# Optimization experiments

Hardware: AMD Instinct MI355X
Metric: run time of the kernel (lower is better)

## Reference

```python
"""Hybrid autoregressive decoder trunk (YOCO-style dual path), 4 layers.

Layers 0..DEPTH//2-1 (self-decoder): S5 complex-diagonal state-space mixer + squared-ReLU MLP.
After the last S5 layer (including its MLP) one shared K/V (both differential branches) is
projected from the residual stream; layers DEPTH//2..DEPTH-1 (cross-decoder) run causal
differential attention against that single K/V with their own query projections.
A single T5 relative-position bias table (32 buckets x heads) is shared by all attention layers.
Every sub-layer uses sandwich RMSNorm (pre and post); the post-norm output is added to the residual.

Input  x: (BATCH, SEQ, D_MODEL) float32
Output  : (BATCH, SEQ, D_MODEL)
"""
import math
import jax, jax.numpy as jnp
from jax import lax

D_MODEL = 1024
BATCH = 4
SEQ = 8192
DEPTH = 4

N_SSM_LAYERS = DEPTH // 2
N_ATTN_LAYERS = DEPTH - N_SSM_LAYERS
SSM_GROUP = 16
SSM_GROUPS = D_MODEL // SSM_GROUP
SSM_STATE = 64
DT_MIN = 1e-3
DT_MAX = 1e-1
HEAD_DIM = 64
V_DIM = 2 * HEAD_DIM
N_HEADS = D_MODEL // (2 * HEAD_DIM)
QK_WIDTH = N_HEADS * 2 * HEAD_DIM
V_WIDTH = N_HEADS * V_DIM
D_FF = 4 * D_MODEL
NUM_BUCKETS = 32
MAX_DISTANCE = 128
Q_BLOCK = 128
NORM_EPS = 1e-6
NEG_INF = -1e30


def _rms_norm(x, gain):
    xf = x.astype(jnp.float32)
    y = xf * lax.rsqrt(jnp.mean(xf * xf, axis=-1, keepdims=True) + NORM_EPS)
    return (y * gain.astype(jnp.float32)).astype(x.dtype)


def _sq_relu_mlp(h, w_up, w_down):
    a = jax.nn.relu(h @ w_up)
    return (a * a) @ w_down


def _complex_linear_combine(left, right):
    a_re1, a_im1, b_re1, b_im1 = left
    a_re2, a_im2, b_re2, b_im2 = right
    a_re = a_re1 * a_re2 - a_im1 * a_im2
    a_im = a_re1 * a_im2 + a_im1 * a_re2
    b_re = a_re2 * b_re1 - a_im2 * b_im1 + b_re2
    b_im = a_re2 * b_im1 + a_im2 * b_re1 + b_im2
    return (a_re, a_im, b_re, b_im)


def _s5_mixer(h, w_in, a_re, a_im, log_dt, b_re, b_im, c_re, c_im, d_skip, w_glu):
    bsz, seqlen, _ = h.shape
    u = (h @ w_in).astype(jnp.float32).reshape(bsz, seqlen, SSM_GROUPS, SSM_GROUP)
    dt = jnp.exp(log_dt.astype(jnp.float32))[:, None]
    lr = a_re.astype(jnp.float32)
    li = a_im.astype(jnp.float32)
    mag = jnp.exp(lr * dt)
    ab_re = mag * jnp.cos(li * dt)
    ab_im = mag * jnp.sin(li * dt)
    den = lr * lr + li * li
    coef_re = ((ab_re - 1.0) * lr + ab_im * li) / den
    coef_im = (ab_im * lr - (ab_re - 1.0) * li) / den
    br = b_re.astype(jnp.float32)
    bi = b_im.astype(jnp.float32)
    bb_re = coef_re[..., None] * br - coef_im[..., None] * bi
    bb_im = coef_re[..., None] * bi + coef_im[..., None] * br
    bu_re = jnp.einsum('blgc,gpc->blgp', u, bb_re)
    bu_im = jnp.einsum('blgc,gpc->blgp', u, bb_im)
    a_seq_re = jnp.broadcast_to(ab_re, (1, seqlen, SSM_GROUPS, SSM_STATE))
    a_seq_im = jnp.broadcast_to(ab_im, (1, seqlen, SSM_GROUPS, SSM_STATE))
    _, _, s_re, s_im = lax.associative_scan(
        _complex_linear_combine, (a_seq_re, a_seq_im, bu_re, bu_im), axis=1)
    y = (jnp.einsum('blgp,gcp->blgc', s_re, c_re.astype(jnp.float32))
         - jnp.einsum('blgp,gcp->blgc', s_im, c_im.astype(jnp.float32)))
    y = y + d_skip.astype(jnp.float32).reshape(SSM_GROUPS, SSM_GROUP) * u
    y = jax.nn.gelu(y.reshape(bsz, seqlen, D_MODEL)).astype(h.dtype)
    val, gate = jnp.split(y @ w_glu, 2, axis=-1)
    return val * jax.nn.sigmoid(gate)


def _shared_kv(x, kv_norm, w_kv):
    bsz, seqlen, _ = x.shape
    kv = _rms_norm(x, kv_norm) @ w_kv
    k = kv[..., :QK_WIDTH].reshape(bsz, seqlen, N_HEADS, 2, HEAD_DIM)
    v = kv[..., QK_WIDTH:].reshape(bsz, seqlen, N_HEADS, V_DIM)
    k1 = jnp.transpose(k[..., 0, :], (0, 2, 1, 3))
    k2 = jnp.transpose(k[..., 1, :], (0, 2, 1, 3))
    v = jnp.transpose(v, (0, 2, 1, 3))
    return k1, k2, v


def _t5_bucket(rel):
    n = jnp.maximum(rel, 0)
    max_exact = NUM_BUCKETS // 2
    large = max_exact + (jnp.log(jnp.maximum(n, max_exact).astype(jnp.float32) / max_exact)
                         / math.log(MAX_DISTANCE / max_exact)
                         * (NUM_BUCKETS - max_exact)).astype(jnp.int32)
    large = jnp.minimum(large, NUM_BUCKETS - 1)
    return jnp.where(n < max_exact, n, large)


def _block_probs(q, k, bias, causal, scale):
    s = jnp.einsum('bhqd,bhkd->bhqk', q, k).astype(jnp.float32) * scale + bias
    return jax.nn.softmax(jnp.where(causal, s, NEG_INF), axis=-1)


def _diff_attention_mixer(h, k1, k2, v, w_q, lq1, lk1, lq2, lk2, head_norm, w_o,
                          rel_bias, lam_init):
    bsz, seqlen, _ = h.shape
    q = (h @ w_q).reshape(bsz, seqlen, N_HEADS, 2, HEAD_DIM)
    q1 = jnp.transpose(q[..., 0, :], (0, 2, 1, 3))
    q2 = jnp.transpose(q[..., 1, :], (0, 2, 1, 3))
    lam = (jnp.exp(jnp.sum(lq1.astype(jnp.float32) * lk1.astype(jnp.float32)))
           - jnp.exp(jnp.sum(lq2.astype(jnp.float32) * lk2.astype(jnp.float32)))
           + lam_init)
    scale = HEAD_DIM ** -0.5
    table = rel_bias.astype(jnp.float32)
    blocks = []
    for start in range(0, seqlen, Q_BLOCK):
        end = start + Q_BLOCK
        rel = jnp.arange(start, end)[:, None] - jnp.arange(end)[None, :]
        causal = rel >= 0
        bias = jnp.transpose(table[_t5_bucket(rel)], (2, 0, 1))
        p1 = _block_probs(q1[:, :, start:end], k1[:, :, :end], bias, causal, scale)
        p2 = _block_probs(q2[:, :, start:end], k2[:, :, :end], bias, causal, scale)
        w = p1 - lam * p2
        blocks.append(jnp.einsum('bhqk,bhkv->bhqv', w, v[:, :, :end].astype(jnp.float32)))
    o = jnp.concatenate(blocks, axis=2)
    o = o * lax.rsqrt(jnp.mean(o * o, axis=-1, keepdims=True) + NORM_EPS)
    o = o * head_norm.astype(jnp.float32) * (1.0 - lam_init)
    o = jnp.transpose(o, (0, 2, 1, 3)).reshape(bsz, seqlen, V_WIDTH).astype(h.dtype)
    return o @ w_o


def setup_inputs(seed: int = 0) -> dict:
    key = jax.random.key(seed)
    ks = jax.random.split(key, 32)
    f32 = jnp.float32

    def nrm(k, shape, scale):
        return jax.random.normal(k, shape, f32) * scale

    def gain(k, shape):
        return 1.0 + nrm(k, shape, 0.05)

    na, nb = N_SSM_LAYERS, N_ATTN_LAYERS
    x = nrm(ks[0], (BATCH, SEQ, D_MODEL), 1.0)
    norm_mixer_pre = gain(ks[1], (DEPTH, D_MODEL))
    norm_mixer_post = gain(ks[2], (DEPTH, D_MODEL))
    norm_mlp_pre = gain(ks[3], (DEPTH, D_MODEL))
    norm_mlp_post = gain(ks[4], (DEPTH, D_MODEL))
    mlp_w_up = nrm(ks[5], (DEPTH, D_MODEL, D_FF), D_MODEL ** -0.5)
    mlp_w_down = nrm(ks[6], (DEPTH, D_FF, D_MODEL), D_FF ** -0.5)
    ssm_w_in = nrm(ks[7], (na, D_MODEL, D_MODEL), D_MODEL ** -0.5)
    ssm_a_re = -0.5 + nrm(ks[8], (na, SSM_GROUPS, SSM_STATE), 0.01)
    ssm_a_im = (math.pi * jnp.arange(SSM_STATE, dtype=f32))[None, None, :] \
        + nrm(ks[9], (na, SSM_GROUPS, SSM_STATE), 0.01)
    ssm_log_dt = jax.random.uniform(ks[10], (na, SSM_GROUPS), f32,
                                    minval=math.log(DT_MIN), maxval=math.log(DT_MAX))
    ssm_b_re = nrm(ks[11], (na, SSM_GROUPS, SSM_STATE, SSM_GROUP), SSM_GROUP ** -0.5)
    ssm_b_im = nrm(ks[12], (na, SSM_GROUPS, SSM_STATE, SSM_GROUP), SSM_GROUP ** -0.5)
    ssm_c_re = nrm(ks[13], (na, SSM_GROUPS, SSM_GROUP, SSM_STATE), SSM_STATE ** -0.5)
    ssm_c_im = nrm(ks[14], (na, SSM_GROUPS, SSM_GROUP, SSM_STATE), SSM_STATE ** -0.5)
    ssm_d = nrm(ks[15], (na, D_MODEL), 1.0)
    ssm_w_glu = nrm(ks[16], (na, D_MODEL, 2 * D_MODEL), D_MODEL ** -0.5)
    kv_norm = gain(ks[17], (D_MODEL,))
    w_kv = nrm(ks[18], (D_MODEL, QK_WIDTH + V_WIDTH), D_MODEL ** -0.5)
    attn_w_q = nrm(ks[19], (nb, D_MODEL, QK_WIDTH), D_MODEL ** -0.5)
    attn_lambda_q1 = nrm(ks[20], (nb, HEAD_DIM), 0.1)
    attn_lambda_k1 = nrm(ks[21], (nb, HEAD_DIM), 0.1)
    attn_lambda_q2 = nrm(ks[22], (nb, HEAD_DIM), 0.1)
    attn_lambda_k2 = nrm(ks[23], (nb, HEAD_DIM), 0.1)
    attn_head_norm = gain(ks[24], (nb, V_DIM))
    attn_w_o = nrm(ks[25], (nb, V_WIDTH, D_MODEL), V_WIDTH ** -0.5)
    rel_bias = nrm(ks[26], (NUM_BUCKETS, N_HEADS), 0.3)
    return {"x": x,
            "norm_mixer_pre": norm_mixer_pre, "norm_mixer_post": norm_mixer_post,
            "norm_mlp_pre": norm_mlp_pre, "norm_mlp_post": norm_mlp_post,
            "mlp_w_up": mlp_w_up, "mlp_w_down": mlp_w_down,
            "ssm_w_in": ssm_w_in, "ssm_a_re": ssm_a_re, "ssm_a_im": ssm_a_im,
            "ssm_log_dt": ssm_log_dt, "ssm_b_re": ssm_b_re, "ssm_b_im": ssm_b_im,
            "ssm_c_re": ssm_c_re, "ssm_c_im": ssm_c_im, "ssm_d": ssm_d,
            "ssm_w_glu": ssm_w_glu,
            "kv_norm": kv_norm, "w_kv": w_kv,
            "attn_w_q": attn_w_q, "attn_lambda_q1": attn_lambda_q1,
            "attn_lambda_k1": attn_lambda_k1, "attn_lambda_q2": attn_lambda_q2,
            "attn_lambda_k2": attn_lambda_k2, "attn_head_norm": attn_head_norm,
            "attn_w_o": attn_w_o, "rel_bias": rel_bias}


def reference(x, norm_mixer_pre, norm_mixer_post, norm_mlp_pre, norm_mlp_post,
              mlp_w_up, mlp_w_down,
              ssm_w_in, ssm_a_re, ssm_a_im, ssm_log_dt, ssm_b_re, ssm_b_im,
              ssm_c_re, ssm_c_im, ssm_d, ssm_w_glu,
              kv_norm, w_kv,
              attn_w_q, attn_lambda_q1, attn_lambda_k1, attn_lambda_q2, attn_lambda_k2,
              attn_head_norm, attn_w_o, rel_bias):
    k1 = k2 = v = None
    for layer in range(DEPTH):
        h = _rms_norm(x, norm_mixer_pre[layer])
        if layer < N_SSM_LAYERS:
            i = layer
            mix = _s5_mixer(h, ssm_w_in[i], ssm_a_re[i], ssm_a_im[i], ssm_log_dt[i],
                            ssm_b_re[i], ssm_b_im[i], ssm_c_re[i], ssm_c_im[i],
                            ssm_d[i], ssm_w_glu[i])
        else:
            if layer == N_SSM_LAYERS:
                k1, k2, v = _shared_kv(x, kv_norm, w_kv)
            j = layer - N_SSM_LAYERS
            lam_init = 0.8 - 0.6 * math.exp(-0.3 * layer)
            mix = _diff_attention_mixer(h, k1, k2, v, attn_w_q[j],
                                        attn_lambda_q1[j], attn_lambda_k1[j],
                                        attn_lambda_q2[j], attn_lambda_k2[j],
                                        attn_head_norm[j], attn_w_o[j], rel_bias, lam_init)
        x = x + _rms_norm(mix, norm_mixer_post[layer])
        h = _rms_norm(x, norm_mlp_pre[layer])
        x = x + _rms_norm(_sq_relu_mlp(h, mlp_w_up[layer], mlp_w_down[layer]),
                          norm_mlp_post[layer])
    return x
```

## Files before the change

kernel.hip:

```cpp
#include <hip/hip_runtime.h>
#include <hip/hip_cooperative_groups.h>
#include <cstdio>
#include <cstdint>
namespace cg = cooperative_groups;

#define LAS __attribute__((address_space(3)))
typedef unsigned short bf16_t;
typedef short bf16x8 __attribute__((ext_vector_type(8)));
typedef float f32x4 __attribute__((ext_vector_type(4)));
typedef float f32x16 __attribute__((ext_vector_type(16)));
typedef unsigned u32x4 __attribute__((ext_vector_type(4)));
typedef unsigned u32x2 __attribute__((ext_vector_type(2)));

constexpr int TOK = 32768, DM = 1024, FF = 4096, SEQ = 8192;
constexpr int NG = 64, GS = 16, NP = 64;
constexpr int CL = 32;
constexpr int NCH = TOK / CL;
constexpr int UGP = CL * GS + 2 * NP;
constexpr float EPS = 1e-6f;
constexpr float LOG2E = 1.4426950408889634f;

constexpr size_t MiB = 1u << 20;
constexpr size_t WS_BIAS = 0;
constexpr size_t WS_SCAL = 4096;
constexpr size_t WS_LAML = 8192;
constexpr size_t WS_BAR = 131072;
constexpr size_t WS_UP23 = 1 * MiB;
constexpr size_t WS_DN23 = 17 * MiB;
constexpr size_t WS_KVW = 33 * MiB;
constexpr size_t WS_QW = 37 * MiB;
constexpr size_t WS_OW = 41 * MiB;
constexpr size_t WS_UP01 = 45 * MiB;
constexpr size_t WS_DN01 = 61 * MiB;
constexpr size_t WS_WIN = 77 * MiB;
constexpr size_t WS_GLU = 81 * MiB;
constexpr size_t WS_TM = 89 * MiB;
constexpr size_t WS_SIN = 169 * MiB;
constexpr size_t WS_K = 45 * MiB;
constexpr size_t WS_VT = 109 * MiB;
constexpr size_t WS_HM = 186 * MiB;
// ... 55 lines not shown
}

typedef f32x4 Acc[2][2][4][2];
__device__ __forceinline__ u32x4 pack8(const f32x4 v0, const f32x4 v1) { u32x4 w; w.x = cvt_pk_bf16(v0[0], v0[1]); w.y = cvt_pk_bf16(v0[2], v0[3]); w.z = cvt_pk_bf16(v1[0], v1[1]); w.w = cvt_pk_bf16(v1[2], v1[3]); return w; }

__device__ __forceinline__ void epilogue(const Job& jb, const Acc& acc, const Unit& u) {
    int t_ = threadIdx.x; asm volatile("" : "+v"(t_));
    const int wid_ = __builtin_amdgcn_readfirstlane(t_ >> 6), wr = wid_ >> 2, wc = wid_ & 3, fr = t_ & 15, fq = (t_ & 63) >> 4;
    const int row0 = u.pm * BM + wr * 64 + fr;
#ifdef EPI_MASK
    const int epi_ = ((1 << jb.epi) & EPI_MASK) ? jb.epi : 0;
#else
    const int epi_ = jb.epi;
#endif
    if (epi_ == EPI_STORE || epi_ == EPI_RELU2) {
        bf16_t* O = (bf16_t*)jb.O; const int col0 = u.pn * BM + wc * 32 + 8 * fq; const bool r2 = epi_ == EPI_RELU2; const float scale = jb.scale;
#pragma unroll
        for (int ai = 0; ai < 2; ++ai)
#pragma unroll
            for (int m = 0; m < 4; ++m) { bf16_t* rowp = O + (size_t)(row0 + ai * HALF + m * 16) * jb.ldc + col0;
#pragma unroll
                for (int bj = 0; bj < 2; ++bj) { f32x4 v0 = acc[ai][bj][m][0], v1 = acc[ai][bj][m][1];
                    if (r2) {
#pragma unroll
                        for (int e = 0; e < 4; ++e) { const float a = fmaxf(v0[e], 0.f), b = fmaxf(v1[e], 0.f); v0[e] = a * a; v1[e] = b * b; } }
                    v0 = v0 * scale; v1 = v1 * scale;
                    *(u32x4*)(rowp + bj * HALF) = pack8(v0, v1); } }
    } else if (epi_ == EPI_GLU) {
        bf16_t* O = (bf16_t*)jb.O; const int col0 = u.pn * HALF + wc * 32 + 8 * fq;
#pragma unroll
        for (int ai = 0; ai < 2; ++ai)
#pragma unroll
            for (int m = 0; m < 4; ++m) { bf16_t* rowp = O + (size_t)(row0 + ai * HALF + m * 16) * DM + col0;
                f32x4 o0, o1;
#pragma unroll
                for (int e = 0; e < 4; ++e) { o0[e] = acc[ai][0][m][0][e] * frcp(1.0f + fexp2(-acc[ai][1][m][0][e] * LOG2E)); o1[e] = acc[ai][0][m][1][e] * frcp(1.0f + fexp2(-acc[ai][1][m][1][e] * LOG2E)); }
                *(u32x4*)rowp = pack8(o0, o1); }
    } else if (epi_ == EPI_UG) {
        bf16_t* Ug = (bf16_t*)jb.O;
#pragma unroll
        for (int ai = 0; ai < 2; ++ai)
#pragma unroll
            for (int m = 0; m < 4; ++m) { const int tok = row0 + ai * HALF + m * 16;
#pragma unroll
                for (int bj = 0; bj < 2; ++bj) { const int g = u.pn * 16 + bj * 8 + wc * 2 + (fq >> 1);
                    *(u32x4*)(Ug + ((size_t)(g * NCH + (tok >> 5)) * UGP + (tok & 31) * 16 + (fq & 1) * 8)) = pack8(acc[ai][bj][m][0], acc[ai][bj][m][1]); } }
    } else if (epi_ == EPI_Z) {
        float* Z = (float*)jb.O; const int col0 = wc * 32 + 8 * fq;
#pragma unroll
        for (int ai = 0; ai < 2; ++ai)
#pragma unroll
            for (int m = 0; m < 4; ++m) { float* p = Z + (size_t)(row0 + ai * HALF + m * 16) * 128 + col0;
                *(f32x4*)p = acc[ai][0][m][0]; *(f32x4*)(p + 4) = acc[ai][0][m][1]; }
    } else if (epi_ == EPI_VT) {
        bf16_t* O = (bf16_t*)jb.O; const int col0 = u.pn * BM + wc * 32 + 8 * fq;
#pragma unroll
        for (int ai = 0; ai < 2; ++ai)
#pragma unroll
            for (int m = 0; m < 4; ++m) { const int row = row0 + ai * HALF + m * 16;
#pragma unroll
                for (int bj = 0; bj < 2; ++bj) { const int col = col0 + bj * HALF;
                    const size_t off = ((size_t)(((col >> 13) * 8 + (row >> 7)) * 128 + ((col & 8191) >> 6)) << 13) + (row & 127) * 64 + (col & 63);
                    *(u32x4*)(O + off) = pack8(acc[ai][bj][m][0], acc[ai][bj][m][1]); } }
    } else {
        const bf16_t* Ug = (const bf16_t*)jb.x1; const float* dsk = (const float*)jb.x2; bf16_t* YG = (bf16_t*)jb.O;
        const int g = u.pm >> 2, n0 = (u.pm & 3) * BM + wr * 64 + fr, c0 = (u.pn & 1) * BM + wc * 32 + 8 * fq;
        const int co0 = (fq & 1) * 8;
        const f32x4 d0 = *(const f32x4*)(dsk + g * 16 + co0), d1 = *(const f32x4*)(dsk + g * 16 + co0 + 4);
#pragma unroll
        for (int ai = 0; ai < 2; ++ai)
#pragma unroll
            for (int m = 0; m < 4; ++m) { const int n = n0 + ai * HALF + m * 16;
#pragma unroll
                for (int bj = 0; bj < 2; ++bj) { const int cc = c0 + bj * HALF, j = cc >> 4;
                    const u32x4 uu = *(const u32x4*)(Ug + ((size_t)(g * NCH + n) * UGP + cc));
                    const f32x4 v0 = acc[ai][bj][m][0], v1 = acc[ai][bj][m][1];
                    f32x4 y0, y1;
                    y0[0] = v0[0] + d0[0] * bf_lo(uu.x); y0[1] = v0[1] + d0[1] * bf_hi(uu.x); y0[2] = v0[2] + d0[2] * bf_lo(uu.y); y0[3] = v0[3] + d0[3] * bf_hi(uu.y);
// ... 150 lines not shown
            __builtin_amdgcn_fence(__ATOMIC_ACQUIRE, "agent");
            asm volatile("s_waitcnt vmcnt(0)" ::: "memory");
        }
    }
    __syncthreads();
}

struct Params {
    const float* in[27];
    float* out;
    unsigned char* ws;
};

struct Ctx { LAS unsigned char* lds; int tid, lane, wid, G, bx, vc; };

__device__ __forceinline__ bool wdesc(int i, const Params& p, const float*& src, bf16_t*& dst, int& K, int& N, int& glu) {
    unsigned char* ws = p.ws; glu = 0;
    if (i < 4) { src = p.in[5] + (size_t)i * DM * FF; dst = (bf16_t*)(ws + (i < 2 ? WS_UP01 : WS_UP23)) + (size_t)(i & 1) * DM * FF; K = DM; N = FF; return true; }
    if (i < 8) { const int l = i - 4; src = p.in[6] + (size_t)l * DM * FF; dst = (bf16_t*)(ws + (l < 2 ? WS_DN01 : WS_DN23)) + (size_t)(l & 1) * DM * FF; K = FF; N = DM; return true; }
    if (i < 10) { const int l = i - 8; src = p.in[7] + (size_t)l * DM * DM; dst = (bf16_t*)(ws + WS_WIN) + (size_t)l * DM * DM; K = DM; N = DM; return true; }
    if (i < 12) { const int l = i - 10; src = p.in[16] + (size_t)l * DM * 2 * DM; dst = (bf16_t*)(ws + WS_GLU) + (size_t)l * DM * 2 * DM; K = DM; N = 2 * DM; glu = 1; return true; }
    if (i < 13) { src = p.in[18]; dst = (bf16_t*)(ws + WS_KVW); K = DM; N = 2 * DM; return true; }
    if (i < 15) { const int l = i - 13; src = p.in[19] + (size_t)l * DM * DM; dst = (bf16_t*)(ws + WS_QW) + (size_t)l * DM * DM; K = DM; N = DM; return true; }
    if (i < 17) { const int l = i - 15; src = p.in[25] + (size_t)l * DM * DM; dst = (bf16_t*)(ws + WS_OW) + (size_t)l * DM * DM; K = DM; N = DM; return true; }
    return false;
}
__device__ __forceinline__ bool wlocate(int f, const Params& p, const float*& src, bf16_t*& dst, int& K, int& N, int& n0, int& k0, int& sc0) {
    int base = 0;
    for (int i = 0; ; ++i) {
        int glu;
        if (!wdesc(i, p, src, dst, K, N, glu)) return false;
        const int ntk = K >> 6, nt = ntk * (N >> 6);
        if (f < base + nt) { const int t = f - base; n0 = (t / ntk) << 6; k0 = (t % ntk) << 6;
            sc0 = glu ? (((n0 >> 7) & 1) * DM + (n0 >> 8) * 128 + (n0 & 127)) : n0; return true; }
        base += nt;
    }
}
constexpr int NCONV_TILES = 11264;
__device__ void convert_weights(const Ctx& c, const Params& p) {
    LAS float* T = (LAS float*)c.lds;
    int f, fstep, fend;
    if (c.G == 256) { if (c.bx < 128) { f = c.bx; fstep = 128; fend = 128 * 38; } else { f = 128 * 38 + (c.bx - 128); fstep = 128; fend = NCONV_TILES; } }
    else { f = c.bx; fstep = c.G; fend = NCONV_TILES; }
    const float* src; bf16_t* dst; int K, N, n0, k0, sc0;
    bool have = (f < fend) && wlocate(f, p, src, dst, K, N, n0, k0, sc0);
    f32x4 v0, v1;
    const int ctid = opaque_tid(); const int kk = ctid >> 4, c4 = (ctid & 15) * 4;
    if (have) { v0 = *(const f32x4*)(src + (size_t)(k0 + kk) * N + sc0 + c4); v1 = *(const f32x4*)(src + (size_t)(k0 + 32 + kk) * N + sc0 + c4); }
    int par = 0;
    while (have) {
        const f32x4 a0 = v0, a1 = v1; bf16_t* cdst = dst; const int cK = K, cn0 = n0, ck0 = k0;
        f += fstep;
        have = (f < fend) && wlocate(f, p, src, dst, K, N, n0, k0, sc0);
        if (have) { v0 = *(const f32x4*)(src + (size_t)(k0 + kk) * N + sc0 + c4); v1 = *(const f32x4*)(src + (size_t)(k0 + 32 + kk) * N + sc0 + c4); }
        LAS float* Tb = T + par * (64 * 65);
        Tb[(c4 + 0) * 65 + kk] = a0[0]; Tb[(c4 + 1) * 65 + kk] = a0[1]; Tb[(c4 + 2) * 65 + kk] = a0[2]; Tb[(c4 + 3) * 65 + kk] = a0[3];
        Tb[(c4 + 0) * 65 + 32 + kk] = a1[0]; Tb[(c4 + 1) * 65 + 32 + kk] = a1[1]; Tb[(c4 + 2) * 65 + 32 + kk] = a1[2]; Tb[(c4 + 3) * 65 + 32 + kk] = a1[3];
        __syncthreads();
        { const int nn = ctid >> 3, k8 = (ctid & 7) * 8; const LAS float* r = Tb + nn * 65 + k8;
          u32x4 w; w.x = cvt_pk_bf16(r[0], r[1]); w.y = cvt_pk_bf16(r[2], r[3]); w.z = cvt_pk_bf16(r[4], r[5]); w.w = cvt_pk_bf16(r[6], r[7]);
          *(u32x4*)(cdst + (size_t)(cn0 + nn) * cK + ck0 + k8) = w; }
        par ^= 1;
    }
    __syncthreads();
}

__device__ void ssm_tables(const Ctx& c, const Params& p, int layer, int g) {
    LAS float* lamp = (LAS float*)c.lds;
    LAS float* bbar = lamp + 33 * 64 * 2;
// ... 76 lines not shown
        int bk = n;
        if (n >= 16) { const int th[16] = {16, 19, 21, 24, 27, 31, 35, 40, 46, 52, 59, 67, 77, 87, 99, 113}; bk = 15;
#pragma unroll
            for (int q = 0; q < 16; ++q) bk += (n >= th[q]) ? 1 : 0; }
        bt[e] = (p.in[26][bk * 8 + h] - p.in[26][31 * 8 + h]) * LOG2E;
    }
    if (stid < 2) {
        const int j = stid; float s1 = 0.f, s2 = 0.f;
        for (int q = 0; q < 64; ++q) { s1 += p.in[20][j * 64 + q] * p.in[21][j * 64 + q]; s2 += p.in[22][j * 64 + q] * p.in[23][j * 64 + q]; }
        const float li = 0.8f - 0.6f * expf(-0.3f * (float)(j + 2));
        float* sc = (float*)(p.ws + WS_SCAL) + j * 4;
        sc[0] = expf(s1) - expf(s2) + li; sc[1] = 1.0f - li; sc[2] = 0.f; sc[3] = 0.f;
    }
}

__device__ void norm_phase(const Ctx& c, const void* xin_, int xin_f32, void* xout_, int xout_f32, const bf16_t* mix, const float* gpost, const float* gpre, bf16_t* hout, const float* gkv, bf16_t* hkv) {
    const float* xin = (const float*)xin_; const bf16_t* xin16 = (const bf16_t*)xin_; float* xout = (float*)xout_; bf16_t* xout16 = (bf16_t*)xout_;
    const int tid_ = opaque_tid(), lane = tid_ & 63, wid_ = __builtin_amdgcn_readfirstlane(tid_ >> 6);
    for (int r0 = (wid_ * c.G + c.bx) * 4; r0 < TOK; r0 += 8 * c.G * 4) {
        f32x4 xv[4][4]; u32x4 xw[4][2]; u32x4 mw[4][2];
        if (xin_f32) {
#pragma unroll
            for (int rr = 0; rr < 4; ++rr)
#pragma unroll
                for (int k = 0; k < 2; ++k) { const float* xp = xin + (size_t)(r0 + rr) * DM + k * 512 + lane * 8; xv[rr][2 * k] = *(const f32x4*)xp; xv[rr][2 * k + 1] = *(const f32x4*)(xp + 4); }
        } else {
#pragma unroll
            for (int rr = 0; rr < 4; ++rr)
#pragma unroll
                for (int k = 0; k < 2; ++k) xw[rr][k] = *(const u32x4*)(xin16 + (size_t)(r0 + rr) * DM + k * 512 + lane * 8);
        }
// ... 17 lines not shown
                for (int k = 0; k < 2; ++k) { const u32x4 w = xw[rr][k];
                    x[k * 8 + 0] = bf_lo(w.x); x[k * 8 + 1] = bf_hi(w.x); x[k * 8 + 2] = bf_lo(w.y); x[k * 8 + 3] = bf_hi(w.y); x[k * 8 + 4] = bf_lo(w.z); x[k * 8 + 5] = bf_hi(w.z); x[k * 8 + 6] = bf_lo(w.w); x[k * 8 + 7] = bf_hi(w.w); }
            }
            if (mix) {
                float mv[16]; float ss = 0.f;
#pragma unroll
                for (int k = 0; k < 2; ++k) { const u32x4 w = mw[rr][k];
                    mv[k * 8 + 0] = bf_lo(w.x); mv[k * 8 + 1] = bf_hi(w.x); mv[k * 8 + 2] = bf_lo(w.y); mv[k * 8 + 3] = bf_hi(w.y); mv[k * 8 + 4] = bf_lo(w.z); mv[k * 8 + 5] = bf_hi(w.z); mv[k * 8 + 6] = bf_lo(w.w); mv[k * 8 + 7] = bf_hi(w.w); }
#pragma unroll
                for (int e = 0; e < 16; ++e) ss += mv[e] * mv[e];
                ss = wave_sum(ss);
                const float rs = rsqrtf(ss * (1.0f / DM) + EPS);
#pragma unroll
                for (int k = 0; k < 2; ++k) { const float* gp = gpost + k * 512 + lane * 8; const f32x4 ga = *(const f32x4*)gp, gb = *(const f32x4*)(gp + 4);
#pragma unroll
                    for (int e = 0; e < 4; ++e) { x[k * 8 + e] += mv[k * 8 + e] * rs * ga[e]; x[k * 8 + 4 + e] += mv[k * 8 + 4 + e] * rs * gb[e]; }
                    if (xout_f32) { float* xo = xout + (size_t)row * DM + k * 512 + lane * 8;
                        *(f32x4*)xo = (f32x4){x[k * 8 + 0], x[k * 8 + 1], x[k * 8 + 2], x[k * 8 + 3]}; *(f32x4*)(xo + 4) = (f32x4){x[k * 8 + 4], x[k * 8 + 5], x[k * 8 + 6], x[k * 8 + 7]}; }
                    else { u32x4 wx; wx.x = cvt_pk_bf16(x[k * 8 + 0], x[k * 8 + 1]); wx.y = cvt_pk_bf16(x[k * 8 + 2], x[k * 8 + 3]); wx.z = cvt_pk_bf16(x[k * 8 + 4], x[k * 8 + 5]); wx.w = cvt_pk_bf16(x[k * 8 + 6], x[k * 8 + 7]);
                        *(u32x4*)(xout16 + (size_t)row * DM + k * 512 + lane * 8) = wx;
                        x[k * 8 + 0] = bf_lo(wx.x); x[k * 8 + 1] = bf_hi(wx.x); x[k * 8 + 2] = bf_lo(wx.y); x[k * 8 + 3] = bf_hi(wx.y); x[k * 8 + 4] = bf_lo(wx.z); x[k * 8 + 5] = bf_hi(wx.z); x[k * 8 + 6] = bf_lo(wx.w); x[k * 8 + 7] = bf_hi(wx.w); } }
            }
            if (gpre) {
                float ss = 0.f;
#pragma unroll
                for (int e = 0; e < 16; ++e) ss += x[e] * x[e];
                ss = wave_sum(ss);
                const float rs = rsqrtf(ss * (1.0f / DM) + EPS);
#pragma unroll
                for (int k = 0; k < 2; ++k) { const float* gp = gpre + k * 512 + lane * 8; const f32x4 ga = *(const f32x4*)gp, gb = *(const f32x4*)(gp + 4);
                    u32x4 w; w.x = cvt_pk_bf16(x[k * 8 + 0] * rs * ga[0], x[k * 8 + 1] * rs * ga[1]); w.y = cvt_pk_bf16(x[k * 8 + 2] * rs * ga[2], x[k * 8 + 3] * rs * ga[3]);
                    w.z = cvt_pk_bf16(x[k * 8 + 4] * rs * gb[0], x[k * 8 + 5] * rs * gb[1]); w.w = cvt_pk_bf16(x[k * 8 + 6] * rs * gb[2], x[k * 8 + 7] * rs * gb[3]);
                    *(u32x4*)(hout + (size_t)row * DM + k * 512 + lane * 8) = w;
                    if (gkv) { const float* kp = gkv + k * 512 + lane * 8; const f32x4 ka = *(const f32x4*)kp, kb = *(const f32x4*)(kp + 4);
                        u32x4 w2; w2.x = cvt_pk_bf16(x[k * 8 + 0] * rs * ka[0], x[k * 8 + 1] * rs * ka[1]); w2.y = cvt_pk_bf16(x[k * 8 + 2] * rs * ka[2], x[k * 8 + 3] * rs * ka[3]);
                        w2.z = cvt_pk_bf16(x[k * 8 + 4] * rs * kb[0], x[k * 8 + 5] * rs * kb[1]); w2.w = cvt_pk_bf16(x[k * 8 + 6] * rs * kb[2], x[k * 8 + 7] * rs * kb[3]);
                        *(u32x4*)(hkv + (size_t)row * DM + k * 512 + lane * 8) = w2; } }
            }
        }
    }
}

__device__ void scan_phase(const Ctx& c, const Params& p, int layer) {
    const float* Z = (const float*)(p.ws + WS_Z); bf16_t* Ug = (bf16_t*)(p.ws + WS_UG);
    const float* lamL = (const float*)(p.ws + WS_LAML) + (size_t)layer * NG * NP * 2;
    const int tid_ = opaque_tid(), wid_ = __builtin_amdgcn_readfirstlane(tid_ >> 6);
    for (int pr = wid_ * c.G + c.bx; pr < 4 * NG; pr += 8 * c.G) {
        const int b = pr >> 6, g = pr & 63, pp = tid_ & 63;
        const float lr = lamL[(g * NP + pp) * 2], li = lamL[(g * NP + pp) * 2 + 1];
        float sr = 0.f, si = 0.f;
        const size_t row0 = (size_t)g * NCH + b * 256;
#pragma unroll 8
// ... 193 lines not shown

    enum { K_PRO = 0, K_WIN = 1, K_Z = 2, K_SCAN = 3, K_Y = 4, K_GLU = 5, K_NORMA = 6, K_UP = 7, K_DOWN = 8, K_NORMB = 9, K_K = 10, K_VT = 11, K_Q = 12, K_ATTN = 13, K_O = 14 };
    for (int ph = 0; ph < 35; ++ph) {
        int kind, layer;
        if (ph == 0) { kind = K_PRO; layer = 0; }
        else if (ph < 19) { layer = (ph - 1) / 9; kind = 1 + (ph - 1) % 9; }
        else { int k; if (ph < 28) { layer = 2; k = ph - 19; } else { layer = 3; k = ph - 26; }
            kind = k < 3 ? K_K + k : (k == 3 ? K_ATTN : (k == 4 ? K_O : K_NORMA + (k - 5))); }
        const int j = layer & 1;
        if (kind == K_SCAN) continue;
        for (int rep = 0; rep < (((REPEAT_MASK >> kind) & 1) ? 2 : 1); ++rep) {
        { int t_ = threadIdx.x; asm volatile("" : "+v"(t_)); c.tid = t_; c.lane = t_ & 63; c.wid = __builtin_amdgcn_readfirstlane(t_ >> 6); }
        const bool is_gemm = (kind == K_WIN) | (kind == K_Z) | (kind == K_Y) | (kind == K_GLU) | (kind == K_UP) | (kind == K_DOWN) | (kind == K_K) | (kind == K_VT) | (kind == K_Q) | (kind == K_O);
        if (is_gemm) {
            pg8::Job jb; jb.lda = DM; jb.ldb = DM; jb.K = DM; jb.ord = pg8::ORD_STATIC; jb.M = TOK; jb.N = DM; jb.epi = pg8::EPI_STORE; jb.ldc = DM; jb.scale = 1.0f; jb.O = HM; jb.x1 = nullptr; jb.x2 = nullptr; jb.A = HM; jb.Bt = nullptr;
            switch (kind) {
            case K_WIN: jb.Bt = (const bf16_t*)(ws + WS_WIN) + (size_t)j * DM * DM; jb.epi = pg8::EPI_UG; jb.O = UG; break;
            case K_Z: jb.A = UG; jb.Bt = (const bf16_t*)(ws + WS_SIN) + (size_t)j * NG * 128 * 512; jb.lda = UGP; jb.ldb = 512; jb.K = 512; jb.ord = pg8::ORD_Z; jb.epi = pg8::EPI_Z; jb.O = Zb; break;
            case K_Y: jb.A = UG; jb.Bt = (const bf16_t*)(ws + WS_TM) + (size_t)j * NG * 512 * UGP; jb.lda = UGP; jb.ldb = UGP; jb.K = UGP; jb.ord = pg8::ORD_Y; jb.epi = pg8::EPI_Y; jb.O = YG; jb.x1 = UG; jb.x2 = p.in[15] + (size_t)j * DM; break;
            case K_GLU: jb.A = YG; jb.Bt = (const bf16_t*)(ws + WS_GLU) + (size_t)j * DM * 2 * DM; jb.N = 2 * DM; jb.epi = pg8::EPI_GLU; break;
            case K_UP: jb.Bt = (const bf16_t*)(ws + (layer < 2 ? WS_UP01 : WS_UP23)) + (size_t)j * DM * FF; jb.N = FF; jb.epi = pg8::EPI_RELU2; jb.O = ACT; jb.ldc = FF; break;
            case K_DOWN: jb.A = ACT; jb.Bt = (const bf16_t*)(ws + (layer < 2 ? WS_DN01 : WS_DN23)) + (size_t)j * DM * FF; jb.lda = FF; jb.ldb = FF; jb.K = FF; break;
            case K_K: jb.A = HKV; jb.Bt = (const bf16_t*)(ws + WS_KVW); jb.O = Kb; break;
            case K_VT: jb.A = (const bf16_t*)(ws + WS_KVW) + (size_t)DM * DM; jb.Bt = HKV; jb.M = DM; jb.N = TOK; jb.O = Vtb; jb.epi = pg8::EPI_VT; break;
            case K_Q: jb.Bt = (const bf16_t*)(ws + WS_QW) + (size_t)j * DM * DM; jb.O = Qb; jb.scale = 0.125f * LOG2E; break;
            default:   jb.A = ONb; jb.Bt = (const bf16_t*)(ws + WS_OW) + (size_t)j * DM * DM; break;
            }
#ifndef NO_GEMM
            pg8::gemm_phase(c.lds, jb, c.G, c.bx, c.vc, c.tid);
#endif
            if (kind == K_Z) scan_after_z(c, p, j);
        } else if (kind == K_NORMA || kind == K_NORMB || kind == K_PRO) {
            if (kind == K_PRO) {
#ifndef NO_TAB
                for (int u = c.bx; u < 2 * NG; u += c.G) ssm_tables(c, p, u >> 6, u & 63);
#endif
                if (c.bx == c.G - 1) small_tables(c, p);
#ifndef NO_CONV
                convert_weights(c, p);
#endif
            }
            const void* xin = X; void* xout = X; int xin_f32 = 0, xout_f32 = 0; const bf16_t* mix = HM; const float* gpost; const float* gpre; const float* gkv = nullptr;
            if (kind == K_PRO) { xin = p.in[0]; xin_f32 = 1; xout = nullptr; mix = nullptr; gpost = nullptr; gpre = p.in[1]; }
            else if (kind == K_NORMA) { if (layer == 0) { xin = p.in[0]; xin_f32 = 1; } if (layer == 3) xout = Kb; gpost = p.in[2] + layer * DM; gpre = p.in[3] + layer * DM; }
            else { gpost = p.in[4] + layer * DM; gpre = layer < 3 ? p.in[1] + (layer + 1) * DM : nullptr; if (layer == 1) gkv = p.in[17]; if (layer == 3) { xin = Kb; xout_f32 = 1; } }
#ifndef NO_NORM
            norm_phase(c, xin, xin_f32, xout, xout_f32, mix, gpost, gpre, HM, gkv, HKV);
#endif
        } else if (kind == K_SCAN) {
#ifndef NO_SCAN
            scan_phase(c, p, j);
#endif
        } else {
#ifndef NO_ATTN
            attn_phase(c, Qb, Kb, Vtb, ONb, (const float*)(ws + WS_BIAS), (const float*)(ws + WS_SCAL) + j * 4, p.in[24] + j * 128);
#endif
        }
        }
        if (!(kind == K_K || kind == K_VT || ph == 34)) { if (ph == 0) grid.sync(); else { XcdBarrier xb_; xb_.bar = (unsigned*)(ws + WS_BAR); xb_.x = xb_xcc_id(); xb_.st = (volatile LAS unsigned*)(c.lds + 131072); xcd_barrier(xb_); } }
    }
}

// ... 22 lines not shown
```

Measured before the change: 5.993 ms.

## Fold RMSNorm gains into weights and apply per-row rsqrt in GEMM epilogues

The pre-norm gains (mixer, MLP, KV) are folded into the bf16 weights during conversion. The norm phase now writes only a per-token rsqrt scalar instead of materialising the normalized activations (HM, HKV). The consuming GEMMs (W_in, up, K, V^T, Q) read the bf16 residual directly and multiply by the row or column scale in their epilogues; the scale is squared for the squared-ReLU case. This removes a full-size activation write and its later read per norm. In exchange, the unnormalized bf16 residual feeds the MFMA inputs, which changes rounding slightly, and the epilogues do extra scalar loads.

```diff
diff --git a/kernel.hip b/kernel.hip
--- a/kernel.hip
+++ b/kernel.hip
@@ -24,6 +24,7 @@
 constexpr size_t WS_BIAS = 0;
 constexpr size_t WS_SCAL = 4096;
 constexpr size_t WS_LAML = 8192;
+constexpr size_t WS_RS = 786432;
 constexpr size_t WS_BAR = 131072;
 constexpr size_t WS_UP23 = 1 * MiB;
 constexpr size_t WS_DN23 = 17 * MiB;
@@ -109,17 +110,19 @@
     const int epi_ = jb.epi;
 #endif
     if (epi_ == EPI_STORE || epi_ == EPI_RELU2) {
-        bf16_t* O = (bf16_t*)jb.O; const int col0 = u.pn * BM + wc * 32 + 8 * fq; const bool r2 = epi_ == EPI_RELU2; const float scale = jb.scale;
+        bf16_t* O = (bf16_t*)jb.O; const int col0 = u.pn * BM + wc * 32 + 8 * fq; const bool r2 = epi_ == EPI_RELU2; const float scale = jb.scale; const float* rsc = (const float*)jb.x2;
 #pragma unroll
         for (int ai = 0; ai < 2; ++ai)
 #pragma unroll
             for (int m = 0; m < 4; ++m) { bf16_t* rowp = O + (size_t)(row0 + ai * HALF + m * 16) * jb.ldc + col0;
+                float rsv = 1.0f; if (rsc) { rsv = rsc[row0 + ai * HALF + m * 16]; if (r2) rsv = rsv * rsv; }
+                const float sc_ = scale * rsv;
 #pragma unroll
                 for (int bj = 0; bj < 2; ++bj) { f32x4 v0 = acc[ai][bj][m][0], v1 = acc[ai][bj][m][1];
                     if (r2) {
 #pragma unroll
                         for (int e = 0; e < 4; ++e) { const float a = fmaxf(v0[e], 0.f), b = fmaxf(v1[e], 0.f); v0[e] = a * a; v1[e] = b * b; } }
-                    v0 = v0 * scale; v1 = v1 * scale;
+                    v0 = v0 * sc_; v1 = v1 * sc_;
                     *(u32x4*)(rowp + bj * HALF) = pack8(v0, v1); } }
     } else if (epi_ == EPI_GLU) {
         bf16_t* O = (bf16_t*)jb.O; const int col0 = u.pn * HALF + wc * 32 + 8 * fq;
@@ -132,14 +135,14 @@
                 for (int e = 0; e < 4; ++e) { o0[e] = acc[ai][0][m][0][e] * frcp(1.0f + fexp2(-acc[ai][1][m][0][e] * LOG2E)); o1[e] = acc[ai][0][m][1][e] * frcp(1.0f + fexp2(-acc[ai][1][m][1][e] * LOG2E)); }
                 *(u32x4*)rowp = pack8(o0, o1); }
     } else if (epi_ == EPI_UG) {
-        bf16_t* Ug = (bf16_t*)jb.O;
+        bf16_t* Ug = (bf16_t*)jb.O; const float* rsc = (const float*)jb.x2;
 #pragma unroll
         for (int ai = 0; ai < 2; ++ai)
 #pragma unroll
-            for (int m = 0; m < 4; ++m) { const int tok = row0 + ai * HALF + m * 16;
+            for (int m = 0; m < 4; ++m) { const int tok = row0 + ai * HALF + m * 16; const float rsv = rsc[tok];
 #pragma unroll
                 for (int bj = 0; bj < 2; ++bj) { const int g = u.pn * 16 + bj * 8 + wc * 2 + (fq >> 1);
-                    *(u32x4*)(Ug + ((size_t)(g * NCH + (tok >> 5)) * UGP + (tok & 31) * 16 + (fq & 1) * 8)) = pack8(acc[ai][bj][m][0], acc[ai][bj][m][1]); } }
+                    *(u32x4*)(Ug + ((size_t)(g * NCH + (tok >> 5)) * UGP + (tok & 31) * 16 + (fq & 1) * 8)) = pack8(acc[ai][bj][m][0] * rsv, acc[ai][bj][m][1] * rsv); } }
     } else if (epi_ == EPI_Z) {
         float* Z = (float*)jb.O; const int col0 = wc * 32 + 8 * fq;
 #pragma unroll
@@ -148,7 +151,8 @@
             for (int m = 0; m < 4; ++m) { float* p = Z + (size_t)(row0 + ai * HALF + m * 16) * 128 + col0;
                 *(f32x4*)p = acc[ai][0][m][0]; *(f32x4*)(p + 4) = acc[ai][0][m][1]; }
     } else if (epi_ == EPI_VT) {
-        bf16_t* O = (bf16_t*)jb.O; const int col0 = u.pn * BM + wc * 32 + 8 * fq;
+        bf16_t* O = (bf16_t*)jb.O; const int col0 = u.pn * BM + wc * 32 + 8 * fq; const float* rsc = (const float*)jb.x2;
+        const f32x4 ra0 = *(const f32x4*)(rsc + col0), rb0 = *(const f32x4*)(rsc + col0 + 4), ra1 = *(const f32x4*)(rsc + col0 + HALF), rb1 = *(const f32x4*)(rsc + col0 + HALF + 4);
 #pragma unroll
         for (int ai = 0; ai < 2; ++ai)
 #pragma unroll
@@ -156,7 +160,7 @@
 #pragma unroll
                 for (int bj = 0; bj < 2; ++bj) { const int col = col0 + bj * HALF;
                     const size_t off = ((size_t)(((col >> 13) * 8 + (row >> 7)) * 128 + ((col & 8191) >> 6)) << 13) + (row & 127) * 64 + (col & 63);
-                    *(u32x4*)(O + off) = pack8(acc[ai][bj][m][0], acc[ai][bj][m][1]); } }
+                    *(u32x4*)(O + off) = pack8(acc[ai][bj][m][0] * (bj ? ra1 : ra0), acc[ai][bj][m][1] * (bj ? rb1 : rb0)); } }
     } else {
         const bf16_t* Ug = (const bf16_t*)jb.x1; const float* dsk = (const float*)jb.x2; bf16_t* YG = (bf16_t*)jb.O;
         const int g = u.pm >> 2, n0 = (u.pm & 3) * BM + wr * 64 + fr, c0 = (u.pn & 1) * BM + wc * 32 + 8 * fq;
@@ -337,22 +341,22 @@
 
 struct Ctx { LAS unsigned char* lds; int tid, lane, wid, G, bx, vc; };
 
-__device__ __forceinline__ bool wdesc(int i, const Params& p, const float*& src, bf16_t*& dst, int& K, int& N, int& glu) {
-    unsigned char* ws = p.ws; glu = 0;
-    if (i < 4) { src = p.in[5] + (size_t)i * DM * FF; dst = (bf16_t*)(ws + (i < 2 ? WS_UP01 : WS_UP23)) + (size_t)(i & 1) * DM * FF; K = DM; N = FF; return true; }
+__device__ __forceinline__ bool wdesc(int i, const Params& p, const float*& src, bf16_t*& dst, int& K, int& N, int& glu, const float*& gain) {
+    unsigned char* ws = p.ws; glu = 0; gain = nullptr;
+    if (i < 4) { gain = p.in[3] + i * DM; src = p.in[5] + (size_t)i * DM * FF; dst = (bf16_t*)(ws + (i < 2 ? WS_UP01 : WS_UP23)) + (size_t)(i & 1) * DM * FF; K = DM; N = FF; return true; }
     if (i < 8) { const int l = i - 4; src = p.in[6] + (size_t)l * DM * FF; dst = (bf16_t*)(ws + (l < 2 ? WS_DN01 : WS_DN23)) + (size_t)(l & 1) * DM * FF; K = FF; N = DM; return true; }
-    if (i < 10) { const int l = i - 8; src = p.in[7] + (size_t)l * DM * DM; dst = (bf16_t*)(ws + WS_WIN) + (size_t)l * DM * DM; K = DM; N = DM; return true; }
+    if (i < 10) { const int l = i - 8; gain = p.in[1] + l * DM; src = p.in[7] + (size_t)l * DM * DM; dst = (bf16_t*)(ws + WS_WIN) + (size_t)l * DM * DM; K = DM; N = DM; return true; }
     if (i < 12) { const int l = i - 10; src = p.in[16] + (size_t)l * DM * 2 * DM; dst = (bf16_t*)(ws + WS_GLU) + (size_t)l * DM * 2 * DM; K = DM; N = 2 * DM; glu = 1; return true; }
-    if (i < 13) { src = p.in[18]; dst = (bf16_t*)(ws + WS_KVW); K = DM; N = 2 * DM; return true; }
-    if (i < 15) { const int l = i - 13; src = p.in[19] + (size_t)l * DM * DM; dst = (bf16_t*)(ws + WS_QW) + (size_t)l * DM * DM; K = DM; N = DM; return true; }
+    if (i < 13) { gain = p.in[17]; src = p.in[18]; dst = (bf16_t*)(ws + WS_KVW); K = DM; N = 2 * DM; return true; }
+    if (i < 15) { const int l = i - 13; gain = p.in[1] + (2 + l) * DM; src = p.in[19] + (size_t)l * DM * DM; dst = (bf16_t*)(ws + WS_QW) + (size_t)l * DM * DM; K = DM; N = DM; return true; }
     if (i < 17) { const int l = i - 15; src = p.in[25] + (size_t)l * DM * DM; dst = (bf16_t*)(ws + WS_OW) + (size_t)l * DM * DM; K = DM; N = DM; return true; }
     return false;
 }
-__device__ __forceinline__ bool wlocate(int f, const Params& p, const float*& src, bf16_t*& dst, int& K, int& N, int& n0, int& k0, int& sc0) {
+__device__ __forceinline__ bool wlocate(int f, const Params& p, const float*& src, bf16_t*& dst, int& K, int& N, int& n0, int& k0, int& sc0, const float*& gain) {
     int base = 0;
     for (int i = 0; ; ++i) {
         int glu;
-        if (!wdesc(i, p, src, dst, K, N, glu)) return false;
+        if (!wdesc(i, p, src, dst, K, N, glu, gain)) return false;
         const int ntk = K >> 6, nt = ntk * (N >> 6);
         if (f < base + nt) { const int t = f - base; n0 = (t / ntk) << 6; k0 = (t % ntk) << 6;
             sc0 = glu ? (((n0 >> 7) & 1) * DM + (n0 >> 8) * 128 + (n0 & 127)) : n0; return true; }
@@ -365,17 +369,17 @@
     int f, fstep, fend;
     if (c.G == 256) { if (c.bx < 128) { f = c.bx; fstep = 128; fend = 128 * 38; } else { f = 128 * 38 + (c.bx - 128); fstep = 128; fend = NCONV_TILES; } }
     else { f = c.bx; fstep = c.G; fend = NCONV_TILES; }
-    const float* src; bf16_t* dst; int K, N, n0, k0, sc0;
-    bool have = (f < fend) && wlocate(f, p, src, dst, K, N, n0, k0, sc0);
+    const float* src; bf16_t* dst; int K, N, n0, k0, sc0; const float* gain;
+    bool have = (f < fend) && wlocate(f, p, src, dst, K, N, n0, k0, sc0, gain);
     f32x4 v0, v1;
     const int ctid = opaque_tid(); const int kk = ctid >> 4, c4 = (ctid & 15) * 4;
-    if (have) { v0 = *(const f32x4*)(src + (size_t)(k0 + kk) * N + sc0 + c4); v1 = *(const f32x4*)(src + (size_t)(k0 + 32 + kk) * N + sc0 + c4); }
+    if (have) { v0 = *(const f32x4*)(src + (size_t)(k0 + kk) * N + sc0 + c4); v1 = *(const f32x4*)(src + (size_t)(k0 + 32 + kk) * N + sc0 + c4); if (gain) { v0 = v0 * gain[k0 + kk]; v1 = v1 * gain[k0 + 32 + kk]; } }
     int par = 0;
     while (have) {
         const f32x4 a0 = v0, a1 = v1; bf16_t* cdst = dst; const int cK = K, cn0 = n0, ck0 = k0;
         f += fstep;
-        have = (f < fend) && wlocate(f, p, src, dst, K, N, n0, k0, sc0);
-        if (have) { v0 = *(const f32x4*)(src + (size_t)(k0 + kk) * N + sc0 + c4); v1 = *(const f32x4*)(src + (size_t)(k0 + 32 + kk) * N + sc0 + c4); }
+        have = (f < fend) && wlocate(f, p, src, dst, K, N, n0, k0, sc0, gain);
+        if (have) { v0 = *(const f32x4*)(src + (size_t)(k0 + kk) * N + sc0 + c4); v1 = *(const f32x4*)(src + (size_t)(k0 + 32 + kk) * N + sc0 + c4); if (gain) { v0 = v0 * gain[k0 + kk]; v1 = v1 * gain[k0 + 32 + kk]; } }
         LAS float* Tb = T + par * (64 * 65);
         Tb[(c4 + 0) * 65 + kk] = a0[0]; Tb[(c4 + 1) * 65 + kk] = a0[1]; Tb[(c4 + 2) * 65 + kk] = a0[2]; Tb[(c4 + 3) * 65 + kk] = a0[3];
         Tb[(c4 + 0) * 65 + 32 + kk] = a1[0]; Tb[(c4 + 1) * 65 + 32 + kk] = a1[1]; Tb[(c4 + 2) * 65 + 32 + kk] = a1[2]; Tb[(c4 + 3) * 65 + 32 + kk] = a1[3];
@@ -482,7 +486,7 @@
     }
 }
 
-__device__ void norm_phase(const Ctx& c, const void* xin_, int xin_f32, void* xout_, int xout_f32, const bf16_t* mix, const float* gpost, const float* gpre, bf16_t* hout, const float* gkv, bf16_t* hkv) {
+__device__ void norm_phase(const Ctx& c, const void* xin_, int xin_f32, void* xout_, int xout_f32, const bf16_t* mix, const float* gpost, float* rsout) {
     const float* xin = (const float*)xin_; const bf16_t* xin16 = (const bf16_t*)xin_; float* xout = (float*)xout_; bf16_t* xout16 = (bf16_t*)xout_;
     const int tid_ = opaque_tid(), lane = tid_ & 63, wid_ = __builtin_amdgcn_readfirstlane(tid_ >> 6);
     for (int r0 = (wid_ * c.G + c.bx) * 4; r0 < TOK; r0 += 8 * c.G * 4) {
@@ -530,28 +534,22 @@
 #pragma unroll
                 for (int k = 0; k < 2; ++k) { const float* gp = gpost + k * 512 + lane * 8; const f32x4 ga = *(const f32x4*)gp, gb = *(const f32x4*)(gp + 4);
 #pragma unroll
-                    for (int e = 0; e < 4; ++e) { x[k * 8 + e] += mv[k * 8 + e] * rs * ga[e]; x[k * 8 + 4 + e] += mv[k * 8 + 4 + e] * rs * gb[e]; }
-                    if (xout_f32) { float* xo = xout + (size_t)row * DM + k * 512 + lane * 8;
-                        *(f32x4*)xo = (f32x4){x[k * 8 + 0], x[k * 8 + 1], x[k * 8 + 2], x[k * 8 + 3]}; *(f32x4*)(xo + 4) = (f32x4){x[k * 8 + 4], x[k * 8 + 5], x[k * 8 + 6], x[k * 8 + 7]}; }
-                    else { u32x4 wx; wx.x = cvt_pk_bf16(x[k * 8 + 0], x[k * 8 + 1]); wx.y = cvt_pk_bf16(x[k * 8 + 2], x[k * 8 + 3]); wx.z = cvt_pk_bf16(x[k * 8 + 4], x[k * 8 + 5]); wx.w = cvt_pk_bf16(x[k * 8 + 6], x[k * 8 + 7]);
-                        *(u32x4*)(xout16 + (size_t)row * DM + k * 512 + lane * 8) = wx;
-                        x[k * 8 + 0] = bf_lo(wx.x); x[k * 8 + 1] = bf_hi(wx.x); x[k * 8 + 2] = bf_lo(wx.y); x[k * 8 + 3] = bf_hi(wx.y); x[k * 8 + 4] = bf_lo(wx.z); x[k * 8 + 5] = bf_hi(wx.z); x[k * 8 + 6] = bf_lo(wx.w); x[k * 8 + 7] = bf_hi(wx.w); } }
+                    for (int e = 0; e < 4; ++e) { x[k * 8 + e] += mv[k * 8 + e] * rs * ga[e]; x[k * 8 + 4 + e] += mv[k * 8 + 4 + e] * rs * gb[e]; } }
             }
-            if (gpre) {
+#pragma unroll
+            for (int k = 0; k < 2; ++k) {
+                if (xout_f32) { float* xo = xout + (size_t)row * DM + k * 512 + lane * 8;
+                    *(f32x4*)xo = (f32x4){x[k * 8 + 0], x[k * 8 + 1], x[k * 8 + 2], x[k * 8 + 3]}; *(f32x4*)(xo + 4) = (f32x4){x[k * 8 + 4], x[k * 8 + 5], x[k * 8 + 6], x[k * 8 + 7]}; }
+                else { u32x4 wx; wx.x = cvt_pk_bf16(x[k * 8 + 0], x[k * 8 + 1]); wx.y = cvt_pk_bf16(x[k * 8 + 2], x[k * 8 + 3]); wx.z = cvt_pk_bf16(x[k * 8 + 4], x[k * 8 + 5]); wx.w = cvt_pk_bf16(x[k * 8 + 6], x[k * 8 + 7]);
+                    *(u32x4*)(xout16 + (size_t)row * DM + k * 512 + lane * 8) = wx;
+                    x[k * 8 + 0] = bf_lo(wx.x); x[k * 8 + 1] = bf_hi(wx.x); x[k * 8 + 2] = bf_lo(wx.y); x[k * 8 + 3] = bf_hi(wx.y); x[k * 8 + 4] = bf_lo(wx.z); x[k * 8 + 5] = bf_hi(wx.z); x[k * 8 + 6] = bf_lo(wx.w); x[k * 8 + 7] = bf_hi(wx.w); }
+            }
+            if (rsout) {
                 float ss = 0.f;
 #pragma unroll
                 for (int e = 0; e < 16; ++e) ss += x[e] * x[e];
                 ss = wave_sum(ss);
-                const float rs = rsqrtf(ss * (1.0f / DM) + EPS);
-#pragma unroll
-                for (int k = 0; k < 2; ++k) { const float* gp = gpre + k * 512 + lane * 8; const f32x4 ga = *(const f32x4*)gp, gb = *(const f32x4*)(gp + 4);
-                    u32x4 w; w.x = cvt_pk_bf16(x[k * 8 + 0] * rs * ga[0], x[k * 8 + 1] * rs * ga[1]); w.y = cvt_pk_bf16(x[k * 8 + 2] * rs * ga[2], x[k * 8 + 3] * rs * ga[3]);
-                    w.z = cvt_pk_bf16(x[k * 8 + 4] * rs * gb[0], x[k * 8 + 5] * rs * gb[1]); w.w = cvt_pk_bf16(x[k * 8 + 6] * rs * gb[2], x[k * 8 + 7] * rs * gb[3]);
-                    *(u32x4*)(hout + (size_t)row * DM + k * 512 + lane * 8) = w;
-                    if (gkv) { const float* kp = gkv + k * 512 + lane * 8; const f32x4 ka = *(const f32x4*)kp, kb = *(const f32x4*)(kp + 4);
-                        u32x4 w2; w2.x = cvt_pk_bf16(x[k * 8 + 0] * rs * ka[0], x[k * 8 + 1] * rs * ka[1]); w2.y = cvt_pk_bf16(x[k * 8 + 2] * rs * ka[2], x[k * 8 + 3] * rs * ka[3]);
-                        w2.z = cvt_pk_bf16(x[k * 8 + 4] * rs * kb[0], x[k * 8 + 5] * rs * kb[1]); w2.w = cvt_pk_bf16(x[k * 8 + 6] * rs * kb[2], x[k * 8 + 7] * rs * kb[3]);
-                        *(u32x4*)(hkv + (size_t)row * DM + k * 512 + lane * 8) = w2; } }
+                if (lane == 0) rsout[row] = rsqrtf(ss * (1.0f / DM) + EPS);
             }
         }
     }
@@ -775,16 +773,17 @@
         const bool is_gemm = (kind == K_WIN) | (kind == K_Z) | (kind == K_Y) | (kind == K_GLU) | (kind == K_UP) | (kind == K_DOWN) | (kind == K_K) | (kind == K_VT) | (kind == K_Q) | (kind == K_O);
         if (is_gemm) {
             pg8::Job jb; jb.lda = DM; jb.ldb = DM; jb.K = DM; jb.ord = pg8::ORD_STATIC; jb.M = TOK; jb.N = DM; jb.epi = pg8::EPI_STORE; jb.ldc = DM; jb.scale = 1.0f; jb.O = HM; jb.x1 = nullptr; jb.x2 = nullptr; jb.A = HM; jb.Bt = nullptr;
+            const bf16_t* X16 = (const bf16_t*)X; const float* RS = (const float*)(ws + WS_RS);
             switch (kind) {
-            case K_WIN: jb.Bt = (const bf16_t*)(ws + WS_WIN) + (size_t)j * DM * DM; jb.epi = pg8::EPI_UG; jb.O = UG; break;
+            case K_WIN: jb.A = X16; jb.x2 = RS; jb.Bt = (const bf16_t*)(ws + WS_WIN) + (size_t)j * DM * DM; jb.epi = pg8::EPI_UG; jb.O = UG; break;
             case K_Z: jb.A = UG; jb.Bt = (const bf16_t*)(ws + WS_SIN) + (size_t)j * NG * 128 * 512; jb.lda = UGP; jb.ldb = 512; jb.K = 512; jb.ord = pg8::ORD_Z; jb.epi = pg8::EPI_Z; jb.O = Zb; break;
             case K_Y: jb.A = UG; jb.Bt = (const bf16_t*)(ws + WS_TM) + (size_t)j * NG * 512 * UGP; jb.lda = UGP; jb.ldb = UGP; jb.K = UGP; jb.ord = pg8::ORD_Y; jb.epi = pg8::EPI_Y; jb.O = YG; jb.x1 = UG; jb.x2 = p.in[15] + (size_t)j * DM; break;
             case K_GLU: jb.A = YG; jb.Bt = (const bf16_t*)(ws + WS_GLU) + (size_t)j * DM * 2 * DM; jb.N = 2 * DM; jb.epi = pg8::EPI_GLU; break;
-            case K_UP: jb.Bt = (const bf16_t*)(ws + (layer < 2 ? WS_UP01 : WS_UP23)) + (size_t)j * DM * FF; jb.N = FF; jb.epi = pg8::EPI_RELU2; jb.O = ACT; jb.ldc = FF; break;
+            case K_UP: jb.A = layer == 3 ? (const bf16_t*)Kb : X16; jb.x2 = RS; jb.Bt = (const bf16_t*)(ws + (layer < 2 ? WS_UP01 : WS_UP23)) + (size_t)j * DM * FF; jb.N = FF; jb.epi = pg8::EPI_RELU2; jb.O = ACT; jb.ldc = FF; break;
             case K_DOWN: jb.A = ACT; jb.Bt = (const bf16_t*)(ws + (layer < 2 ? WS_DN01 : WS_DN23)) + (size_t)j * DM * FF; jb.lda = FF; jb.ldb = FF; jb.K = FF; break;
-            case K_K: jb.A = HKV; jb.Bt = (const bf16_t*)(ws + WS_KVW); jb.O = Kb; break;
-            case K_VT: jb.A = (const bf16_t*)(ws + WS_KVW) + (size_t)DM * DM; jb.Bt = HKV; jb.M = DM; jb.N = TOK; jb.O = Vtb; jb.epi = pg8::EPI_VT; break;
-            case K_Q: jb.Bt = (const bf16_t*)(ws + WS_QW) + (size_t)j * DM * DM; jb.O = Qb; jb.scale = 0.125f * LOG2E; break;
+            case K_K: jb.A = X16; jb.x2 = RS; jb.Bt = (const bf16_t*)(ws + WS_KVW); jb.O = Kb; break;
+            case K_VT: jb.A = (const bf16_t*)(ws + WS_KVW) + (size_t)DM * DM; jb.Bt = X16; jb.x2 = RS; jb.M = DM; jb.N = TOK; jb.O = Vtb; jb.epi = pg8::EPI_VT; break;
+            case K_Q: jb.A = X16; jb.x2 = RS; jb.Bt = (const bf16_t*)(ws + WS_QW) + (size_t)j * DM * DM; jb.O = Qb; jb.scale = 0.125f * LOG2E; break;
             default:   jb.A = ONb; jb.Bt = (const bf16_t*)(ws + WS_OW) + (size_t)j * DM * DM; break;
             }
 #ifndef NO_GEMM
@@ -801,12 +800,12 @@
                 convert_weights(c, p);
 #endif
             }
-            const void* xin = X; void* xout = X; int xin_f32 = 0, xout_f32 = 0; const bf16_t* mix = HM; const float* gpost; const float* gpre; const float* gkv = nullptr;
-            if (kind == K_PRO) { xin = p.in[0]; xin_f32 = 1; xout = nullptr; mix = nullptr; gpost = nullptr; gpre = p.in[1]; }
-            else if (kind == K_NORMA) { if (layer == 0) { xin = p.in[0]; xin_f32 = 1; } if (layer == 3) xout = Kb; gpost = p.in[2] + layer * DM; gpre = p.in[3] + layer * DM; }
-            else { gpost = p.in[4] + layer * DM; gpre = layer < 3 ? p.in[1] + (layer + 1) * DM : nullptr; if (layer == 1) gkv = p.in[17]; if (layer == 3) { xin = Kb; xout_f32 = 1; } }
+            const void* xin = X; void* xout = X; int xin_f32 = 0, xout_f32 = 0; const bf16_t* mix = HM; const float* gpost = nullptr; float* rsout = (float*)(ws + WS_RS);
+            if (kind == K_PRO) { xin = p.in[0]; xin_f32 = 1; mix = nullptr; }
+            else if (kind == K_NORMA) { if (layer == 3) xout = Kb; gpost = p.in[2] + layer * DM; }
+            else { gpost = p.in[4] + layer * DM; if (layer == 3) { xin = Kb; xout_f32 = 1; rsout = nullptr; } }
 #ifndef NO_NORM
-            norm_phase(c, xin, xin_f32, xout, xout_f32, mix, gpost, gpre, HM, gkv, HKV);
+            norm_phase(c, xin, xin_f32, xout, xout_f32, mix, gpost, rsout);
 #endif
         } else if (kind == K_SCAN) {
 #ifndef NO_SCAN
```

After: 5.904 ms. No clear change (-1.5%).
